# Performance work log

Measured on AMD Instinct MI355X. Metric: run time of the kernel, lower is better.

The kernel has to match this reference:

```python
"""Hybrid decoder trunk: DEPTH layers of a macaron block with two parallel causal token mixers.

Per layer (pre-RMSNorm everywhere):
  x <- x + 1/2 * SwiGLU_1(RMSNorm(x))
  h  = RMSNorm(x)
  one combined projection of h -> [q | k | v | forget logits | rnn x-branch | rnn gate-branch | merge gate A | merge gate R]
  A: forgetting attention (FoX): per-head QK-RMSNorm, logits q.k/sqrt(d) + (c_t - c_s), c = cumsum(log sigmoid(f)), causal, no RoPE
  R: Griffin recurrent branch: causal depthwise conv (width 4) -> RG-LRU (associative scan) * GeLU(gate branch)
  each branch projected to D_MODEL, merged by per-channel sigmoid gates from h, then one output projection
  x <- x + W_out(sig(gA)*yA + sig(gR)*yR)
  x <- x + 1/2 * SwiGLU_2(RMSNorm(x))
Input  x: (BATCH, SEQ, D_MODEL) float32; all weights stacked with a leading DEPTH axis.
Output:   (BATCH, SEQ, D_MODEL).
"""
import jax, jax.numpy as jnp
from jax import lax

D_MODEL = 1024
BATCH = 2
SEQ = 16384
DEPTH = 4

N_HEADS = 8
HEAD_DIM = 128
D_ATTN = N_HEADS * HEAD_DIM
Q_BLOCK = 128
FORGET_BIAS = 2.0
D_RNN = D_MODEL
N_RNN_BLOCKS = 16
RNN_BLOCK = D_RNN // N_RNN_BLOCKS
CONV_WIDTH = 4
LRU_C = 8.0
D_FF = 2816
NORM_EPS = 1e-6

SPLIT_POINTS = (
    D_ATTN,
    2 * D_ATTN,
    3 * D_ATTN,
    3 * D_ATTN + N_HEADS,
    3 * D_ATTN + N_HEADS + D_RNN,
    3 * D_ATTN + N_HEADS + 2 * D_RNN,
    3 * D_ATTN + N_HEADS + 2 * D_RNN + D_MODEL,
)
N_IN = 3 * D_ATTN + N_HEADS + 2 * D_RNN + 2 * D_MODEL


def rms_norm(x, g):
    xf = x.astype(jnp.float32)
    y = xf * lax.rsqrt(jnp.mean(xf * xf, axis=-1, keepdims=True) + NORM_EPS)
    return (y * g.astype(jnp.float32)).astype(x.dtype)


def swiglu(x, w_gate, w_up, w_down):
    return (jax.nn.silu(x @ w_gate) * (x @ w_up)) @ w_down


def forgetting_attention(q, k, v, log_f):
    """q,k,v: (B,S,H,hd); log_f: (B,S,H) float32. Returns (B,S,H*hd)."""
    B, S = q.shape[0], q.shape[1]
    nb = S // Q_BLOCK
    scale = HEAD_DIM ** -0.5
    c = jnp.cumsum(log_f, axis=1).transpose(0, 2, 1)
    q = q.transpose(0, 2, 1, 3)
    k = k.transpose(0, 2, 1, 3)
    v = v.transpose(0, 2, 1, 3)
    qb = q.reshape(B, N_HEADS, nb, Q_BLOCK, HEAD_DIM).transpose(2, 0, 1, 3, 4)
    cb = c.reshape(B, N_HEADS, nb, Q_BLOCK).transpose(2, 0, 1, 3)
    k_pos = jnp.arange(S)

    def one_block(args):
        q_i, c_i, i = args
        s = jnp.einsum('bhqd,bhkd->bhqk', q_i, k).astype(jnp.float32) * scale
        s = s + (c_i[..., :, None] - c[:, :, None, :])
        q_pos = i * Q_BLOCK + jnp.arange(Q_BLOCK)
        mask = k_pos[None, :] <= q_pos[:, None]
        s = jnp.where(mask, s, -jnp.inf)
        p = jax.nn.softmax(s, axis=-1)
        return jnp.einsum('bhqk,bhkd->bhqd', p.astype(v.dtype), v)

    out = lax.map(one_block, (qb, cb, jnp.arange(nb)))
    return out.transpose(1, 0, 3, 2, 4).reshape(B, S, D_ATTN)


def causal_depthwise_conv(x, w, b):
    """x: (B,S,C); w: (CONV_WIDTH,C); b: (C,). y_t = b + sum_k w[k] x_{t-(CONV_WIDTH-1)+k}."""
    S = x.shape[1]
    xp = jnp.pad(x, ((0, 0), (CONV_WIDTH - 1, 0), (0, 0)))
    y = b
    for tap in range(CONV_WIDTH):
        y = y + xp[:, tap:tap + S, :] * w[tap]
    return y


def block_diag_linear(x, w, b):
    """x: (B,S,D_RNN); w: (N_RNN_BLOCKS,RNN_BLOCK,RNN_BLOCK); b: (D_RNN,)."""
    B, S = x.shape[0], x.shape[1]
    xb = x.reshape(B, S, N_RNN_BLOCKS, RNN_BLOCK)
    return jnp.einsum('bsnc,ncd->bsnd', xb, w).reshape(B, S, D_RNN) + b


def rg_lru(x, w_a, b_a, w_x, b_x, lam):
    """Real-gated linear recurrent unit over positions. x: (B,S,D_RNN)."""
    xf = x.astype(jnp.float32)
    r = jax.nn.sigmoid(block_diag_linear(x, w_a, b_a).astype(jnp.float32))
    i = jax.nn.sigmoid(block_diag_linear(x, w_x, b_x).astype(jnp.float32))
    log_a = -LRU_C * r * jax.nn.softplus(-lam.astype(jnp.float32))
    a = jnp.exp(log_a)
    u = jnp.sqrt(-jnp.expm1(2.0 * log_a)) * (i * xf)

    def combine(left, right):
        a1, b1 = left
        a2, b2 = right
        return a1 * a2, a2 * b1 + b2

    _, h = lax.associative_scan(combine, (a, u), axis=1)
    return h.astype(x.dtype)


def setup_inputs(seed: int = 0) -> dict:
    key = jax.random.key(seed)
    ks = jax.random.split(key, 24)
    L, D, F = DEPTH, D_MODEL, D_FF
    nrm = lambda k, shape, fan_in: jax.random.normal(k, shape, jnp.float32) * (fan_in ** -0.5)
    gain = lambda k, shape: 1.0 + 0.02 * jax.random.normal(k, shape, jnp.float32)
    bias = lambda k, shape: 0.02 * jax.random.normal(k, shape, jnp.float32)

    x = jax.random.normal(ks[0], (BATCH, SEQ, D), jnp.float32)
    b_in = bias(ks[6], (L, N_IN))
    b_in = b_in.at[:, SPLIT_POINTS[2]:SPLIT_POINTS[3]].add(FORGET_BIAS)
    u = jax.random.uniform(ks[15], (L, D_RNN), jnp.float32, 0.9, 0.999)
    lru_lambda = jnp.log(u) - jnp.log1p(-u)
    return {
        "x": x,
        "ffn1_norm": gain(ks[1], (L, D)),
        "ffn1_w_gate": nrm(ks[2], (L, D, F), D),
        "ffn1_w_up": nrm(ks[3], (L, D, F), D),
        "ffn1_w_down": nrm(ks[4], (L, F, D), F),
        "mix_norm": gain(ks[5], (L, D)),
        "w_in": nrm(ks[7], (L, D, N_IN), D),
        "b_in": b_in,
        "q_norm": gain(ks[8], (L, HEAD_DIM)),
        "k_norm": gain(ks[9], (L, HEAD_DIM)),
        "conv_w": nrm(ks[10], (L, CONV_WIDTH, D_RNN), CONV_WIDTH),
        "conv_b": bias(ks[11], (L, D_RNN)),
        "lru_w_a": nrm(ks[12], (L, N_RNN_BLOCKS, RNN_BLOCK, RNN_BLOCK), RNN_BLOCK),
        "lru_b_a": bias(ks[13], (L, D_RNN)),
        "lru_w_x": nrm(ks[14], (L, N_RNN_BLOCKS, RNN_BLOCK, RNN_BLOCK), RNN_BLOCK),
        "lru_b_x": bias(ks[16], (L, D_RNN)),
        "lru_lambda": lru_lambda,
        "w_o_attn": nrm(ks[17], (L, D_ATTN, D), D_ATTN),
        "w_o_rnn": nrm(ks[18], (L, D_RNN, D), D_RNN),
        "w_out": nrm(ks[19], (L, D, D), D),
        "ffn2_norm": gain(ks[20], (L, D)),
        "ffn2_w_gate": nrm(ks[21], (L, D, F), D),
        "ffn2_w_up": nrm(ks[22], (L, D, F), D),
        "ffn2_w_down": nrm(ks[23], (L, F, D), F),
    }


def reference(x, ffn1_norm, ffn1_w_gate, ffn1_w_up, ffn1_w_down, mix_norm, w_in, b_in,
              q_norm, k_norm, conv_w, conv_b, lru_w_a, lru_b_a, lru_w_x, lru_b_x, lru_lambda,
              w_o_attn, w_o_rnn, w_out, ffn2_norm, ffn2_w_gate, ffn2_w_up, ffn2_w_down):
    B, S = x.shape[0], x.shape[1]
    for l in range(DEPTH):
        x = x + 0.5 * swiglu(rms_norm(x, ffn1_norm[l]), ffn1_w_gate[l], ffn1_w_up[l], ffn1_w_down[l])

        h = rms_norm(x, mix_norm[l])
        proj = h @ w_in[l] + b_in[l]
        q, k, v, f_logit, xr, gr, g_attn, g_rnn = jnp.split(proj, SPLIT_POINTS, axis=-1)

        q = rms_norm(q.reshape(B, S, N_HEADS, HEAD_DIM), q_norm[l])
        k = rms_norm(k.reshape(B, S, N_HEADS, HEAD_DIM), k_norm[l])
        v = v.reshape(B, S, N_HEADS, HEAD_DIM)
        log_f = jax.nn.log_sigmoid(f_logit.astype(jnp.float32))
        y_attn = forgetting_attention(q, k, v, log_f) @ w_o_attn[l]

        xr = causal_depthwise_conv(xr, conv_w[l], conv_b[l])
        yr = rg_lru(xr, lru_w_a[l], lru_b_a[l], lru_w_x[l], lru_b_x[l], lru_lambda[l]) * jax.nn.gelu(gr)
        y_rnn = yr @ w_o_rnn[l]

        merged = jax.nn.sigmoid(g_attn) * y_attn + jax.nn.sigmoid(g_rnn) * y_rnn
        x = x + merged @ w_out[l]

        x = x + 0.5 * swiglu(rms_norm(x, ffn2_norm[l]), ffn2_w_gate[l], ffn2_w_up[l], ffn2_w_down[l])
    return x
```

## Files before the change

kernel.hip:

```cpp
#include <hip/hip_runtime.h>
#include <hip/hip_cooperative_groups.h>
#include <cstdio>
#include <cstdint>
namespace cg = cooperative_groups;

#define DEVI __device__ __forceinline__
typedef unsigned short bf16_t;
typedef short bf16x8 __attribute__((ext_vector_type(8)));
typedef short s16x4 __attribute__((ext_vector_type(4)));
typedef float f32x4 __attribute__((ext_vector_type(4)));
typedef float f32x16 __attribute__((ext_vector_type(16)));
typedef unsigned u32x4 __attribute__((ext_vector_type(4)));
typedef unsigned u32x2 __attribute__((ext_vector_type(2)));

constexpr int T_TOK = 32768, SEQ = 16384, DM = 1024, DFF = 2816, NIN = 7176, NINP = 7168, DEPTH = 4;
constexpr size_t UNIT = (size_t)T_TOK * DM * 2;
constexpr size_t WS_WIN = 8 * UNIT;
constexpr size_t WS_WOA = WS_WIN + (size_t)NINP * DM * 2;
constexpr size_t WS_WOR = WS_WOA + (size_t)DM * DM * 2;
constexpr size_t WS_WOUT = WS_WOR + (size_t)DM * DM * 2;
constexpr size_t WS_LRU = WS_WOUT + (size_t)DM * DM * 2;
constexpr size_t WS_LOGF = WS_LRU + 16 * 128 * 64 * 2;
constexpr size_t WS_CS = WS_LOGF + (size_t)T_TOK * 8 * 4;
constexpr size_t WS_JLO = WS_CS + (size_t)16 * SEQ * 4;
constexpr size_t WS_AGGA = WS_JLO + 4096;
constexpr size_t WS_AGGH = WS_AGGA + (size_t)2 * 128 * 1024 * 4;
constexpr size_t WS_CARRY = WS_AGGH + (size_t)2 * 128 * 1024 * 4;
constexpr size_t WS_BAR = WS_CARRY + (size_t)2 * 128 * 1024 * 4;
constexpr size_t WS_END = WS_BAR + 16384;
constexpr size_t FFW_GU = 4 * UNIT;
constexpr size_t FFW_D = FFW_GU + (size_t)2 * DFF * DM * 2;
constexpr int LDS_BAR = 147456;
constexpr int LDS_BYTES = LDS_BAR + 16;
#ifndef REPEAT_MASK
#define REPEAT_MASK 0x0
#endif
#ifndef SYNC_REPS
#define SYNC_REPS 1
#endif

DEVI unsigned cvtpk(float lo, float hi) { unsigned r; asm volatile("v_cvt_pk_bf16_f32 %0, %1, %2" : "=v"(r) : "v"(lo), "v"(hi)); return r; }
DEVI float bflo(unsigned w) { return __uint_as_float(w << 16); }
DEVI float bfhi(unsigned w) { return __uint_as_float(w & 0xffff0000u); }
DEVI float sigmoidf_(float x) { return __builtin_amdgcn_rcpf(1.f + __expf(-x)); }
DEVI int ltid(int wv) { int t = (wv << 6) | (int)__builtin_amdgcn_mbcnt_hi(~0u, __builtin_amdgcn_mbcnt_lo(~0u, 0u)); asm volatile("" : "+v"(t)); return t; }
DEVI int lbid() { int t = blockIdx.x; asm volatile("" : "+s"(t)); return t; }
DEVI int lgrid() { int t = gridDim.x; asm volatile("" : "+s"(t)); return t; }
template <int CTRL> DEVI float dpp(float x) { return __builtin_bit_cast(float, __builtin_amdgcn_mov_dpp(__builtin_bit_cast(int, x), CTRL, 0xf, 0xf, true)); }
template <int CTRL> DEVI unsigned dppu(unsigned x) { return (unsigned)__builtin_amdgcn_mov_dpp((int)x, CTRL, 0xf, 0xf, true); }
DEVI float xrow16_sum(float x) {
    auto s = __builtin_amdgcn_permlane16_swap(__float_as_uint(x), __float_as_uint(x), false, false);
    x = __uint_as_float(s[0]) + __uint_as_float(s[1]);
    auto t = __builtin_amdgcn_permlane32_swap(__float_as_uint(x), __float_as_uint(x), false, false);
    return __uint_as_float(t[0]) + __uint_as_float(t[1]);
}
DEVI float xrow16_max(float x) {
    auto s = __builtin_amdgcn_permlane16_swap(__float_as_uint(x), __float_as_uint(x), false, false);
    x = fmaxf(__uint_as_float(s[0]), __uint_as_float(s[1]));
    auto t = __builtin_amdgcn_permlane32_swap(__float_as_uint(x), __float_as_uint(x), false, false);
    return fmaxf(__uint_as_float(t[0]), __uint_as_float(t[1]));
}
DEVI float wave_sum(float v) { v += dpp<0xB1>(v); v += dpp<0x4E>(v); v += dpp<0x124>(v); v += dpp<0x128>(v); return xrow16_sum(v); }
DEVI float wave_max(float v) { v = fmaxf(v, dpp<0xB1>(v)); v = fmaxf(v, dpp<0x4E>(v)); v = fmaxf(v, dpp<0x124>(v)); v = fmaxf(v, dpp<0x128>(v)); return xrow16_max(v); }


#define XB_TMO      128
#define XB_XCNT(j)  (256  + 64 * (j))
#define XB_XSUB(j)  (1280 + 64 * (j))
#define XB_XGEN(j)  (2304 + 64 * (j))
#define XB_TOP      3328
#define XB_TOPGEN   3392
#define XCD_BAR_WORDS 3456
#define XB_SPIN_CAP (1u << 20)
#define LAS __attribute__((address_space(3)))
DEVI unsigned xb_ld(unsigned* p)              { return __hip_atomic_load(p, __ATOMIC_RELAXED, __HIP_MEMORY_SCOPE_AGENT); }
DEVI unsigned xb_add(unsigned* p, unsigned v) { return __hip_atomic_fetch_add(p, v, __ATOMIC_RELAXED, __HIP_MEMORY_SCOPE_AGENT); }
DEVI unsigned xb_xcc_id() { return (unsigned)__builtin_amdgcn_s_getreg((3 << 11) | 20) & 0xFu; }
#define XB_SPIN(cond, bar) do { unsigned _sp = 0; while (cond) { __builtin_amdgcn_s_sleep(1); \
    if ((++_sp & 255u) == 0u) { if (xb_ld(&(bar)[XB_TMO])) break; if (_sp > XB_SPIN_CAP) { atomicAdd(&(bar)[XB_TMO], 1u); break; } } } } while (0)
struct XcdBarrier { unsigned* bar; unsigned x; volatile LAS unsigned* st; };
DEVI XcdBarrier xcd_barrier_post(unsigned* bar, volatile LAS unsigned* st, int wv) {
    XcdBarrier b; b.bar = bar; b.x = xb_xcc_id(); b.st = st;
// ... 37 lines not shown
            XB_SPIN(xb_ld(&bar[XB_XGEN(b.x)]) == gen, bar);
            __builtin_amdgcn_fence(__ATOMIC_ACQUIRE, "agent");
            asm volatile("s_waitcnt vmcnt(0)" ::: "memory");
        }
    }
    __syncthreads();
}

namespace pg8 {
#define PG8_LAS __attribute__((address_space(3)))
constexpr int BM = 256, BK = 64, HALF = 128, HTB = HALF * BK * 2, STAGE_BYTES = 8 * HTB, NXCD = 8, WGM = 8;
__host__ __device__ __forceinline__ int lds_byte(int r, int c) { const int st = (r >> 4) * 2 + (c >> 5), rr = r & 15, cc = c & 31, ob = rr * 64 + cc * 2; return st * 1024 + (ob ^ (((ob >> 9) & 1) << 5)); }
__host__ __device__ __forceinline__ void stage_rc(int b, int& R, int& C) { const int st = b / 1024, sb = b % 1024, swz = sb ^ (((sb >> 9) & 1) << 5); R = (st >> 1) * 16 + swz / 64; C = (st & 1) * 32 + (swz % 64) / 2; }
struct Unit { int pm, pn; };
__host__ __device__ __forceinline__ int perm32(int rho) { const int n = rho >> 4, i = rho & 15; return 8 * (i >> 2) + 4 * n + (i & 3); }
struct Gemm { const bf16_t* A; const bf16_t* Bt; int M, N, K; const bf16_t* A2; int lda; };
struct StaticOrder {
    int nM, nN, nwg, G, c;
    __device__ void init(int M, int N, int G_, int c_) { nM = M / BM; nN = N / BM; nwg = nM * nN; G = G_; c = c_; }
    __device__ bool next(int i, Unit& u) const {
        const long L = (long)i * G + c; if (L >= nwg) return false;
        int wgid = (int)L; { const int q = nwg / NXCD, r = nwg % NXCD, xcd = wgid % NXCD, off = wgid / NXCD; wgid = (xcd < r ? xcd * (q + 1) : r * (q + 1) + (xcd - r) * q) + off; }
        const int nig = WGM * nN, gid = wgid / nig, fm = gid * WGM, gsz = (nM - fm) < WGM ? (nM - fm) : WGM;
        u.pm = fm + ((wgid % nig) % gsz); u.pn = (wgid % nig) / gsz; return true;
    }
};
template <class Epi, class Sched>
__device__ __forceinline__ void gemm_phase(PG8_LAS unsigned char* lds, const Gemm g, const Sched& S, const Epi& E, int wv) {
    const int tid = ltid(wv), wid = __builtin_amdgcn_readfirstlane(tid >> 6), lane = tid & 63, wr = wid >> 2, wc = wid & 3, fr = lane & 15, fq = lane >> 4;
    const int K = g.K, nt = K / BK;
    unsigned voffA[2], voffB[2];
    const int lda = g.lda;
#pragma unroll
    for (int i = 0; i < 2; ++i) { int R, C; stage_rc(tid * 16 + i * 8192, R, C); const int Rb = Epi::ADJ ? (64 * (R >> 5) + perm32(R & 31)) : (Epi::PERM ? ((R & ~31) + perm32(R & 31)) : R);
        voffA[i] = (unsigned)(R * lda + C) * 2u; voffB[i] = (unsigned)(Rb * K + C) * 2u; }
    const size_t kstep = (size_t)(BK * 2);
    const size_t hstepA = (size_t)HALF * lda * 2, hstep = (size_t)HALF * K * 2;
    const size_t tstepA = 2 * hstepA, tstep = 2 * hstep;
    const size_t hb = Epi::ADJ ? (size_t)32 * K * 2 : hstep;
    constexpr bool SPLIT = Epi::SPLIT;
    const int ksp = nt >> 1;
    const unsigned ldsw = (unsigned)wid * 1024u;
    const int aoff = lds_byte(wr * 64 + fr, fq * 8), boff = lds_byte(wc * 32 + fr, fq * 8);
#define PG8_SA(b, h) (((b) * 2 + (h)) * HTB)
#define PG8_SB(b, h) ((4 + (b) * 2 + (h)) * HTB)
#define PG8_STAGE(bufoff, gbase, voff) do { _Pragma("unroll") for (int _i = 0; _i < 2; ++_i) \
        __builtin_amdgcn_global_load_lds((const unsigned*)((const char*)(gbase) + (voff)[_i]), (PG8_LAS unsigned*)(lds + (bufoff) + ldsw + _i * 8192), 16, 0, 0); } while (0)
#define PG8_LDA(dst, b, h) do { _Pragma("unroll") for (int m = 0; m < 4; ++m) _Pragma("unroll") for (int k = 0; k < 2; ++k) dst[m][k] = *(const PG8_LAS bf16x8*)(lds + PG8_SA(b, h) + aoff + m * 2048 + k * 1024); } while (0)
#define PG8_LDB(dst, b, h) do { _Pragma("unroll") for (int n = 0; n < 2; ++n) _Pragma("unroll") for (int k = 0; k < 2; ++k) dst[n][k] = *(const PG8_LAS bf16x8*)(lds + PG8_SB(b, h) + boff + n * 2048 + k * 1024); } while (0)
#define PG8_MMA(ai, bj, At, Bt) do { __builtin_amdgcn_s_setprio(1); _Pragma("unroll") for (int m = 0; m < 4; ++m) _Pragma("unroll") for (int n = 0; n < 2; ++n) _Pragma("unroll") for (int k = 0; k < 2; ++k) \
        acc[ai][bj][m][n] = __builtin_amdgcn_mfma_f32_16x16x32_bf16(Bt[n][k], At[m][k], acc[ai][bj][m][n], 0, 0, 0); __builtin_amdgcn_s_setprio(0); } while (0)
#define PG8_WAIT_V(n) asm volatile("s_waitcnt vmcnt(" #n ")" ::: "memory")
#define PG8_WAIT_L(n) asm volatile("s_waitcnt lgkmcnt(" #n ")" ::: "memory")
#define PG8_BAR __builtin_amdgcn_s_barrier()
#define PG8_SCHED __builtin_amdgcn_sched_barrier(0)
    Unit cur, nxt; int ui = 0;
    if (!S.next(0, cur)) return;
    f32x4 acc[2][2][4][2];
#pragma unroll
    for (int a = 0; a < 2; ++a)
#pragma unroll
        for (int b = 0; b < 2; ++b)
#pragma unroll
            for (int m = 0; m < 4; ++m)
#pragma unroll
                for (int n = 0; n < 2; ++n) acc[a][b][m][n] = (f32x4){0.f, 0.f, 0.f, 0.f};
    bf16x8 At[4][2], B0[2][2], B1[2][2];
    const char* cA = (const char*)g.A + (size_t)cur.pm * tstepA; const char* cB = (const char*)g.Bt + (size_t)cur.pn * tstep;
    const long dA2 = SPLIT ? ((const char*)g.A2 - (const char*)g.A) - (long)ksp * (long)kstep : 0l;
    PG8_STAGE(PG8_SB(0, 0), cB, voffB); PG8_STAGE(PG8_SA(0, 0), cA, voffA); PG8_STAGE(PG8_SB(0, 1), cB + hb, voffB); PG8_STAGE(PG8_SA(0, 1), cA + hstepA, voffA);
    if (wr == 1) PG8_BAR;
    PG8_WAIT_V(4); PG8_BAR;
    PG8_STAGE(PG8_SB(1, 0), cB + kstep, voffB); PG8_STAGE(PG8_SA(1, 0), cA + kstep, voffA); PG8_STAGE(PG8_SB(1, 1), cB + hb + kstep, voffB);
    PG8_WAIT_V(6); PG8_BAR;
    for (;;) {
        const bool has_next = S.next(ui + 1, nxt);
        const char* nA = has_next ? (const char*)g.A + (size_t)nxt.pm * tstepA : cA; const char* nB = has_next ? (const char*)g.Bt + (size_t)nxt.pn * tstep : cB;
        for (int t = 0; t < nt; t += 2) {
            const bool last = (t == nt - 2);
            if constexpr (Epi::MID) { if (t == ksp) E.mid(acc, cur, wr, wc, fr, fq); }
            const char* a1 = cA + (size_t)(t + 1) * kstep + ((SPLIT && t >= ksp) ? dA2 : 0l);
            const char* a2 = last ? nA : cA + (size_t)(t + 2) * kstep + ((SPLIT && t + 2 >= ksp) ? dA2 : 0l); const char* b2 = last ? nB : cB + (size_t)(t + 2) * kstep;
            const char* a3 = a2 + kstep; const char* b3 = b2 + kstep;
            PG8_LDB(B0, 0, 0); PG8_SCHED; PG8_LDA(At, 0, 0); PG8_STAGE(PG8_SA(1, 1), a1 + hstepA, voffA);
            PG8_WAIT_L(8); PG8_BAR; PG8_WAIT_L(0); PG8_MMA(0, 0, At, B0); PG8_BAR; PG8_SCHED;
            PG8_LDB(B1, 0, 1); PG8_STAGE(PG8_SB(0, 0), b2, voffB);
            PG8_BAR; PG8_WAIT_L(0); PG8_MMA(0, 1, At, B1); PG8_BAR;
            PG8_LDA(At, 0, 1); PG8_STAGE(PG8_SA(0, 0), a2, voffA);
            PG8_BAR; PG8_WAIT_L(0); PG8_MMA(1, 0, At, B0); PG8_BAR; PG8_SCHED;
            PG8_STAGE(PG8_SB(0, 1), b2 + hb, voffB);
            PG8_WAIT_V(6); PG8_BAR; PG8_MMA(1, 1, At, B1); PG8_BAR;
            PG8_LDB(B0, 1, 0); PG8_SCHED; PG8_LDA(At, 1, 0); PG8_STAGE(PG8_SA(0, 1), a2 + hstepA, voffA);
            PG8_WAIT_L(8); PG8_BAR; PG8_WAIT_L(0); PG8_MMA(0, 0, At, B0); PG8_BAR; PG8_SCHED;
            PG8_LDB(B1, 1, 1); PG8_STAGE(PG8_SB(1, 0), b3, voffB);
            PG8_BAR; PG8_WAIT_L(0); PG8_MMA(0, 1, At, B1); PG8_BAR;
            PG8_LDA(At, 1, 1); PG8_STAGE(PG8_SA(1, 0), a3, voffA);
            PG8_BAR; PG8_WAIT_L(0); PG8_MMA(1, 0, At, B0); PG8_BAR; PG8_SCHED;
            PG8_STAGE(PG8_SB(1, 1), b3 + hb, voffB);
            PG8_WAIT_V(6); PG8_BAR; PG8_MMA(1, 1, At, B1); PG8_BAR;
        }
        E(acc, cur, wr, wc, fr, fq);
        if (!has_next) break;
#pragma unroll
        for (int a = 0; a < 2; ++a)
#pragma unroll
            for (int b = 0; b < 2; ++b)
#pragma unroll
                for (int m = 0; m < 4; ++m)
#pragma unroll
                    for (int n = 0; n < 2; ++n) acc[a][b][m][n] = (f32x4){0.f, 0.f, 0.f, 0.f};
        cur = nxt; cA = nA; cB = nB; ++ui;
    }
    PG8_WAIT_V(0);
    if (wr == 0) PG8_BAR;
    PG8_BAR;
#undef PG8_SA
#undef PG8_SB
#undef PG8_STAGE
#undef PG8_LDA
#undef PG8_LDB
#undef PG8_MMA
#undef PG8_WAIT_V
#undef PG8_WAIT_L
#undef PG8_BAR
#undef PG8_SCHED
}
}

typedef f32x4 (&AccRef)[2][2][4][2];

struct EpiUp {
    static constexpr bool PERM = true, SPLIT = false, MID = false, ADJ = false;
    bf16_t* Hm;
    DEVI void operator()(AccRef acc, const pg8::Unit& u, int wr, int wc, int fr, int fq) const {
        const int row0 = u.pm * 256 + wr * 64 + fr, col = u.pn * 128 + wc * 32 + 8 * fq;
#pragma unroll
        for (int ai = 0; ai < 2; ++ai)
#pragma unroll
            for (int m = 0; m < 4; ++m) { bf16_t* rowp = Hm + (size_t)(row0 + ai * 128 + m * 16) * DFF + col; float h[8];
#pragma unroll
                for (int j = 0; j < 8; ++j) { const float gt = acc[ai][0][m][j >> 2][j & 3], up = acc[ai][1][m][j >> 2][j & 3]; h[j] = gt * sigmoidf_(gt) * up; }
                u32x4 w; w.x = cvtpk(h[0], h[1]); w.y = cvtpk(h[2], h[3]); w.z = cvtpk(h[4], h[5]); w.w = cvtpk(h[6], h[7]); __builtin_nontemporal_store(w, (u32x4*)rowp); }
    }
};
struct EpiRes {
    static constexpr bool PERM = false, SPLIT = false, MID = false, ADJ = false;
    const float* base; float* out; float alpha;
    DEVI void operator()(AccRef acc, const pg8::Unit& u, int wr, int wc, int fr, int fq) const {
        unsigned o = (unsigned)((u.pm * 256 + wr * 64 + fr) * DM + u.pn * 256 + wc * 32 + 4 * fq) * 4u;
        const bool lo = fr < 8;
        unsigned os = (unsigned)((u.pm * 256 + wr * 64 + (fr & 7)) * DM + u.pn * 256 + wc * 32 + 4 * fq) * 4u + (lo ? 0u : 64u);
#pragma unroll
        for (int ai = 0; ai < 2; ++ai) {
            asm volatile("" : "+v"(o), "+v"(os));
            f32x4 b[4][2][2];
#pragma unroll
            for (int m = 0; m < 4; ++m)
#pragma unroll
                for (int bj = 0; bj < 2; ++bj)
#pragma unroll
                    for (int n = 0; n < 2; ++n) b[m][bj][n] = *(const f32x4*)((const char*)base + o + (unsigned)(m * 16 * DM * 4 + bj * 512 + n * 64));
#pragma unroll
            for (int m = 0; m < 4; ++m)
#pragma unroll
                for (int bj = 0; bj < 2; ++bj) { const f32x4 d0 = b[m][bj][0] + alpha * acc[ai][bj][m][0], d1 = b[m][bj][1] + alpha * acc[ai][bj][m][1];
                    f32x4 t0, t1;
#pragma unroll
                    for (int i = 0; i < 4; ++i) { t0[i] = dpp<0x128>(d0[i]); t1[i] = dpp<0x128>(d1[i]); }
                    const f32x4 sa = lo ? d0 : t1, sb = lo ? t0 : d1;
                    const unsigned oo = os + (unsigned)(m * 16 * DM * 4 + bj * 512);
                    *(f32x4*)((char*)out + oo) = sa; *(f32x4*)((char*)out + oo + 8u * DM * 4u) = sb; }
            o += 128u * DM * 4u; os += 128u * DM * 4u; }
    }
};
struct EpiInProj {
    static constexpr bool PERM = true, SPLIT = false, MID = false, ADJ = true;
    unsigned char* ws; const float* bias; const float* qg; const float* kg; float* Pt;
    DEVI void operator()(AccRef acc, const pg8::Unit& u, int wr, int wc, int fr, int fq) const {
        const int sel = u.pn >> 2; bf16_t* dst = (bf16_t*)(ws + (size_t)(sel + 1) * UNIT);
        const int tcol = wc * 64 + 8 * fq, bcol0 = u.pn * 256 + tcol + (u.pn >= 12 ? 8 : 0);
#pragma unroll
        for (int bj = 0; bj < 2; ++bj)
#pragma unroll
            for (int n = 0; n < 2; ++n) { const f32x4 bv = *(const f32x4*)(bias + bcol0 + bj * 32 + n * 4);
#pragma unroll
                for (int ai = 0; ai < 2; ++ai)
#pragma unroll
                    for (int m = 0; m < 4; ++m) acc[ai][bj][m][n] += bv; }
        if (u.pn < 8) {
#pragma unroll
            for (int ai = 0; ai < 2; ++ai)
#pragma unroll
                for (int m = 0; m < 4; ++m) { float s = 0.f;
#pragma unroll
                    for (int bj = 0; bj < 2; ++bj) { const f32x4 a = acc[ai][bj][m][0], b = acc[ai][bj][m][1];
                        s += (a[0] * a[0] + a[1] * a[1]) + (a[2] * a[2] + a[3] * a[3]) + (b[0] * b[0] + b[1] * b[1]) + (b[2] * b[2] + b[3] * b[3]); }
                    s = xrow16_sum(s);
                    if (fq == 0) Pt[(ai * 128 + wr * 64 + m * 16 + fr) * 4 + wc] = s; }
            asm volatile("s_waitcnt lgkmcnt(0)" ::: "memory"); __builtin_amdgcn_s_barrier(); asm volatile("" ::: "memory");
            const float* gsrc = (u.pn < 4 ? qg : kg) + (wc & 1) * 64 + 8 * fq;
            const f32x4 g00 = *(const f32x4*)gsrc, g01 = *(const f32x4*)(gsrc + 4), g10 = *(const f32x4*)(gsrc + 32), g11 = *(const f32x4*)(gsrc + 36);
#pragma unroll
            for (int ai = 0; ai < 2; ++ai)
#pragma unroll
                for (int m = 0; m < 4; ++m) { const float* pp = Pt + (ai * 128 + wr * 64 + m * 16 + fr) * 4 + (wc & 2);
                    const float rstd = __builtin_amdgcn_rsqf((pp[0] + pp[1]) * (1.f / 128.f) + 1e-6f);
                    acc[ai][0][m][0] *= g00 * rstd; acc[ai][0][m][1] *= g01 * rstd; acc[ai][1][m][0] *= g10 * rstd; acc[ai][1][m][1] *= g11 * rstd; }
        }
        const bool lo = fr < 8;
        bf16_t* sp = dst + (size_t)(u.pm * 256 + wr * 64 + (fr & 7)) * DM + (u.pn & 3) * 256 + tcol + (lo ? 0 : 32);
#pragma unroll
        for (int ai = 0; ai < 2; ++ai)
#pragma unroll
            for (int m = 0; m < 4; ++m) { bf16_t* rowp = sp + (size_t)(ai * 128 + m * 16) * DM;
                const f32x4 a0 = acc[ai][0][m][0], a1 = acc[ai][0][m][1], b0 = acc[ai][1][m][0], b1 = acc[ai][1][m][1];
                const u32x4 w0 = {cvtpk(a0[0], a0[1]), cvtpk(a0[2], a0[3]), cvtpk(a1[0], a1[1]), cvtpk(a1[2], a1[3])}, w1 = {cvtpk(b0[0], b0[1]), cvtpk(b0[2], b0[3]), cvtpk(b1[0], b1[1]), cvtpk(b1[2], b1[3])};
                u32x4 t0, t1;
#pragma unroll
                for (int i = 0; i < 4; ++i) { t0[i] = dppu<0x128>(w0[i]); t1[i] = dppu<0x128>(w1[i]); }
                const u32x4 sa = lo ? w0 : t1, sb = lo ? t0 : w1;
                __builtin_nontemporal_store(sa, (u32x4*)rowp); __builtin_nontemporal_store(sb, (u32x4*)(rowp + 8 * DM)); }
    }
};
struct EpiMergeF {
    static constexpr bool PERM = true, SPLIT = true, MID = true, ADJ = false;
    const bf16_t* gA; const bf16_t* gR; bf16_t* out;
    DEVI void mid(AccRef acc, const pg8::Unit& u, int wr, int wc, int fr, int fq) const {
        unsigned o = (unsigned)((u.pm * 256 + wr * 64 + fr) * DM + u.pn * 256 + wc * 32 + 8 * fq) * 2u;
#pragma unroll
        for (int ai = 0; ai < 2; ++ai) {
            asm volatile("" : "+v"(o));
            u32x4 ga[4][2], gr[4][2];
#pragma unroll
            for (int m = 0; m < 4; ++m)
#pragma unroll
                for (int bj = 0; bj < 2; ++bj) { ga[m][bj] = *(const u32x4*)((const char*)gA + o + (unsigned)(m * 16 * DM * 2 + bj * 256)); gr[m][bj] = *(const u32x4*)((const char*)gR + o + (unsigned)(m * 16 * DM * 2 + bj * 256)); }
#pragma unroll
            for (int m = 0; m < 4; ++m)
#pragma unroll
                for (int bj = 0; bj < 2; ++bj) { const u32x4 a = ga[m][bj], r = gr[m][bj];
                    const float av[8] = {bflo(a.x), bfhi(a.x), bflo(a.y), bfhi(a.y), bflo(a.z), bfhi(a.z), bflo(a.w), bfhi(a.w)};
                    const float rv[8] = {bflo(r.x), bfhi(r.x), bflo(r.y), bfhi(r.y), bflo(r.z), bfhi(r.z), bflo(r.w), bfhi(r.w)};
#pragma unroll
                    for (int j = 0; j < 8; ++j) { const float q = (1.f + __expf(-rv[j])) * __builtin_amdgcn_rcpf(1.f + __expf(-av[j])); acc[ai][bj][m][j >> 2][j & 3] *= q; } }
            o += 128u * DM * 2u; }
    }
    DEVI void operator()(AccRef acc, const pg8::Unit& u, int wr, int wc, int fr, int fq) const {
        unsigned o = (unsigned)((u.pm * 256 + wr * 64 + fr) * DM + u.pn * 256 + wc * 32 + 8 * fq) * 2u;
#pragma unroll
        for (int ai = 0; ai < 2; ++ai) {
            asm volatile("" : "+v"(o));
            u32x4 gr[4][2];
#pragma unroll
            for (int m = 0; m < 4; ++m)
#pragma unroll
                for (int bj = 0; bj < 2; ++bj) gr[m][bj] = *(const u32x4*)((const char*)gR + o + (unsigned)(m * 16 * DM * 2 + bj * 256));
#pragma unroll
            for (int m = 0; m < 4; ++m)
// ... 269 lines not shown
    for (int job = j0; job < 352 + 176; job += jstride) {
        if (job < 352) { const int vt = job >> 2, kg = job & 3; cvt_tile<4>(ColGU{wg, (long)((const char*)wu - (const char*)wg)}, DFF, kg * 256, Wgu, DM, vt * 64, tile, wv); }
        else { const int j = job - 352, vt = j / 11, kg = j % 11; cvt_tile<4>(ColLin{wd}, DM, kg * 256, Wd, DFF, vt * 64, tile, wv); }
    }
}
DEVI void cvt_mix_phase(const float* win, const float* woa, const float* wor, const float* wout, const float* lwa, const float* lwx, unsigned char* ws, char* lds, int wv) {
    float* tile = (float*)(lds + 32768);
    for (int job = lbid(); job < 448 + 192 + 32; job += lgrid()) {
        if (job < 448) { const int vt = job >> 2, kg = job & 3; cvt_tile<4>(ColIn{win}, NIN, kg * 256, (bf16_t*)(ws + WS_WIN), DM, vt * 64, tile, wv); }
        else if (job < 448 + 192) { const int j = job - 448, m = j >> 6, jj = j & 63, vt = jj >> 2, kg = jj & 3;
            const float* src = m == 0 ? woa : (m == 1 ? wor : wout);
            if (m < 2) cvt_tile<4>(ColLin{src}, DM, kg * 256, (bf16_t*)(ws + WS_WOA) + m * DM, 2 * DM, vt * 64, tile, wv);
            else cvt_tile<4>(ColLin{src}, DM, kg * 256, (bf16_t*)(ws + WS_WOUT), DM, vt * 64, tile, wv); }
        else { const int j = job - 448 - 192, gate = j >> 4, n = j & 15; const float* src = (gate ? lwx : lwa) + n * 4096;
            cvt_tile<1>(ColLin{src}, 64, 0, (bf16_t*)(ws + WS_LRU) + n * 8192 + gate * 4096, 64, 0, tile, wv); }
    }
}

DEVI void post_inproj_phase(const float* logf, float* cs, int* jlo, const float* qg, const float* kg, bf16_t* Qb, bf16_t* Kb, char* lds, int wv) {
    const int tid = ltid(wv), lane = tid & 63, wave = tid >> 6;
    if (lbid() < 16) {
        const int bh = lbid(), b = bh >> 3, h = bh & 7;
#define PADI(e) ((e) + ((e) >> 5))
        float* cL = (float*)lds;
        double* wt = (double*)(lds + 69632);
        float* sm = (float*)(lds + 69632 + 64);
        const float* lf = logf + (size_t)bh * SEQ + (size_t)tid * 32;
        float vals[32]; double tot = 0.0;
#pragma unroll
        for (int i = 0; i < 32; i += 4) { const f32x4 v4 = *(const f32x4*)(lf + i); vals[i] = v4[0]; vals[i + 1] = v4[1]; vals[i + 2] = v4[2]; vals[i + 3] = v4[3]; }
#pragma unroll
        for (int i = 0; i < 32; ++i) tot += (double)vals[i];
        double* dt = (double*)(lds + 69632 + 128);
        dt[tid] = tot;
        if (wave == 0) { float gq = fmaxf(fabsf(qg[lane]), fabsf(qg[lane + 64])), gk = fmaxf(fabsf(kg[lane]), fabsf(kg[lane + 64]));
            gq = wave_max(gq); gk = wave_max(gk);
            if (lane == 0) sm[0] = 2.f * 11.313708499f * gq * gk; }
        __syncthreads();
        if (tid < 8) { double a_ = 0.0; for (int i = 0; i < 64; ++i) a_ += dt[tid * 64 + i]; wt[tid] = a_; }
        __syncthreads();
        double run = 0.0; for (int w = 0; w < wave; ++w) run += wt[w];
        for (int i = 0; i < lane; ++i) run += dt[wave * 64 + i];
#pragma unroll
        for (int i = 0; i < 32; ++i) { run += (double)vals[i]; cL[tid * 33 + i] = (float)run; }
        __syncthreads();
#pragma unroll 4
        for (int j = 0; j < 32; ++j) { const int e = j * 512 + tid; cs[(size_t)bh * SEQ + e] = -cL[PADI(e)] * 11.313708499f; }
        if (tid < 64) {
            const int P0 = tid * 256, nj = P0 / 64; const float cP = cL[PADI(P0)], thr = -(104.f + sm[0]);
            int lo = 0, hi = nj;
            while (lo < hi) { const int mid = (lo + hi) >> 1; if (cP - cL[PADI(64 * mid + 63)] >= thr) hi = mid; else lo = mid + 1; }
            jlo[bh * 64 + tid] = lo;
        }
        __syncthreads();
    }
}

DEVI void rnn_local_phase(const bf16_t* xr, const float* convw, const float* convb, const bf16_t* lruT, const float* ba, const float* bx, const float* lam,
                          bf16_t* hloc, bf16_t* pcum, float* aggA, float* aggH, char* lds, int wv) {
    const int tid = ltid(wv), lane = tid & 63, wave = __builtin_amdgcn_readfirstlane(tid >> 6);
    bf16_t* xcb = (bf16_t*)lds;
    float* xcf = (float*)(lds + 18432);
    float* aL = xcf + 128 * 65;
    float* uL = aL + 128 * 65;
    float* segA = uL + 128 * 65;
    float* segH = segA + 512;
    float* cwL = segH + 512;
    const int G = lgrid(), bid = lbid(), ns = G >> 4;
    if (ns == 0 || bid >= ns * 16) return;
    const int cb = bid & 15, slot = bid >> 4, ch0 = cb * 64;
    if (tid < 320) cwL[tid] = tid < 256 ? convw[(tid >> 6) * 1024 + ch0 + (tid & 63)] : convb[ch0 + (tid & 63)];
    const int l16 = lane & 15, q4 = lane >> 4;
    bf16_t* WtL = (bf16_t*)(cwL + 320);
    { const bf16_t* Wt = lruT + cb * 8192;
#pragma unroll
// ... 89 lines not shown
            const float hv[8] = {bflo(hw[q].x), bfhi(hw[q].x), bflo(hw[q].y), bfhi(hw[q].y), bflo(hw[q].z), bfhi(hw[q].z), bflo(hw[q].w), bfhi(hw[q].w)};
            const float pv[8] = {bflo(pw[q].x), bfhi(pw[q].x), bflo(pw[q].y), bfhi(pw[q].y), bflo(pw[q].z), bfhi(pw[q].z), bflo(pw[q].w), bfhi(pw[q].w)};
            const float gv[8] = {bflo(gw[q].x), bfhi(gw[q].x), bflo(gw[q].y), bfhi(gw[q].y), bflo(gw[q].z), bfhi(gw[q].z), bflo(gw[q].w), bfhi(gw[q].w)};
            const float cv[8] = {c0[q][0], c0[q][1], c0[q][2], c0[q][3], c1[q][0], c1[q][1], c1[q][2], c1[q][3]};
            float y[8];
#pragma unroll
            for (int i = 0; i < 8; ++i) { const float x = gv[i], z = 1.5957691216f * (x + 0.044715f * x * x * x); y[i] = (hv[i] + pv[i] * cv[i]) * x * sigmoidf_(z); }
            u32x4 o = {cvtpk(y[0], y[1]), cvtpk(y[2], y[3]), cvtpk(y[4], y[5]), cvtpk(y[6], y[7])};
            *(u32x4*)(gr_yr + idx * 8) = o; }
    }
}

struct Args { const float* in[24]; float* out; unsigned char* ws; int ph_lo, ph_hi; };
enum { I_X = 0, I_F1N, I_F1G, I_F1U, I_F1D, I_MIXN, I_WIN, I_BIN, I_QN, I_KN, I_CW, I_CB, I_LWA, I_LBA, I_LWX, I_LBX, I_LAM, I_WOA, I_WOR, I_WOUT, I_F2N, I_F2G, I_F2U, I_F2D };

__global__ void __launch_bounds__(512, 2) fwd_mega(Args a) {
    extern __shared__ __attribute__((aligned(16))) unsigned char lds[];
    cg::grid_group grid = cg::this_grid();
    char* ldc = (char*)lds; PG8_LAS unsigned char* ldl = (PG8_LAS unsigned char*)lds;
    const int wv = __builtin_amdgcn_readfirstlane((int)(threadIdx.x >> 6));
    if (threadIdx.x < 4) ((LAS unsigned*)(lds + LDS_BAR))[threadIdx.x] = 0u;
    __syncthreads();
    (void)xcd_barrier_post((unsigned*)(a.ws + WS_BAR), (volatile LAS unsigned*)(lds + LDS_BAR), wv);
#define GBAR() do { XcdBarrier xb_; xb_.bar = (unsigned*)(ws + WS_BAR); xb_.x = xb_xcc_id(); xb_.st = (volatile LAS unsigned*)(lds + LDS_BAR); xcd_barrier(xb_, wv); } while (0)
    for (int ph = a.ph_lo; ph < a.ph_hi; ++ph) {
        const int G = lgrid(), bid = lbid();
        int zi = 0; asm volatile("" : "+s"(zi));
#define IN(i) a.in[(i) + zi]
        unsigned char* ws = a.ws; float* xo = a.out;
        asm volatile("" : "+s"(ws), "+s"(xo));
        bf16_t* U0 = (bf16_t*)ws; bf16_t* U1 = (bf16_t*)(ws + UNIT); bf16_t* U2 = (bf16_t*)(ws + 2 * UNIT); bf16_t* U3 = (bf16_t*)(ws + 3 * UNIT);
        bf16_t* U4 = (bf16_t*)(ws + 4 * UNIT); bf16_t* U5 = (bf16_t*)(ws + 5 * UNIT); bf16_t* U6 = (bf16_t*)(ws + 6 * UNIT); bf16_t* U7 = (bf16_t*)(ws + 7 * UNIT);
        const int l = ph >> 4, p = ph & 15;
        if (p == 11) continue;
        const size_t oF = (size_t)l * DM * DFF;
#ifdef ONLY
        if (p != ONLY) continue;
#endif
        for (int rep = 0; rep < (((REPEAT_MASK >> p) & 1) ? 2 : 1); ++rep) {
        if (rep) GBAR();
        switch (p) {
        case 0: {
            cvt_ffn_phase(IN(I_F1G) + oF, IN(I_F1U) + oF, IN(I_F1D) + oF, ws, ldc, bid, G, wv);
            norm_phase(l == 0 ? IN(I_X) : xo, IN(I_F1N) + l * DM, U0, nullptr, nullptr, nullptr, ldc, wv);
        } break;
        case 13:
            norm_phase(xo, IN(I_F2N) + l * DM, U0, nullptr, nullptr, nullptr, ldc, wv);
            break;
        case 1: case 14: {
            pg8::Gemm g{U0, (const bf16_t*)(ws + FFW_GU), T_TOK, 2 * DFF, DM, nullptr, DM}; pg8::StaticOrder S; S.init(T_TOK, 2 * DFF, G, bid);
            EpiUp E{U1}; pg8::gemm_phase(ldl, g, S, E, wv);
        } break;
        case 2: case 15: {
            pg8::Gemm g{U1, (const bf16_t*)(ws + FFW_D), T_TOK, DM, DFF, nullptr, DFF}; pg8::StaticOrder S; S.init(T_TOK, DM, G, bid);
            EpiRes E{(l == 0 && p == 2) ? IN(I_X) : xo, xo, 0.5f}; pg8::gemm_phase(ldl, g, S, E, wv);
        } break;
        case 3: {
            cvt_mix_phase(IN(I_WIN) + (size_t)l * DM * NIN, IN(I_WOA) + (size_t)l * DM * DM, IN(I_WOR) + (size_t)l * DM * DM, IN(I_WOUT) + (size_t)l * DM * DM,
                          IN(I_LWA) + (size_t)l * 65536, IN(I_LWX) + (size_t)l * 65536, ws, ldc, wv);
            norm_phase(xo, IN(I_MIXN) + l * DM, U0, IN(I_WIN) + (size_t)l * DM * NIN, IN(I_BIN) + (size_t)l * NIN + 3072, (float*)(ws + WS_LOGF), ldc, wv);
        } break;
        case 4: {
            pg8::Gemm g{U0, (const bf16_t*)(ws + WS_WIN), T_TOK, NINP, DM, nullptr, DM}; pg8::StaticOrder S; S.init(T_TOK, NINP, G, bid);
            EpiInProj E{ws, IN(I_BIN) + (size_t)l * NIN, IN(I_QN) + l * 128, IN(I_KN) + l * 128, (float*)(ldc + 131072)}; pg8::gemm_phase(ldl, g, S, E, wv);
        } break;
        case 5:
            post_inproj_phase((const float*)(ws + WS_LOGF), (float*)(ws + WS_CS), (int*)(ws + WS_JLO), IN(I_QN) + l * 128, IN(I_KN) + l * 128, U1, U2, ldc, wv);
            break;
        case 6:
            att::phase(U1, U2, U3, U0, (const float*)(ws + WS_CS), (const int*)(ws + WS_JLO), ldc, wv);
            break;
        case 7:
            rnn_local_phase(U4, IN(I_CW) + l * 4096, IN(I_CB) + l * 1024, (const bf16_t*)(ws + WS_LRU), IN(I_LBA) + l * 1024, IN(I_LBX) + l * 1024, IN(I_LAM) + l * 1024,
                            U2, U3, (float*)(ws + WS_AGGA), (float*)(ws + WS_AGGH), ldc, wv);
            break;
        case 8:
            if (bid < 4 || G < 8) rnn_carry_phase((const float*)(ws + WS_AGGA), (const float*)(ws + WS_AGGH), (float*)(ws + WS_CARRY), wv);
            if (G < 8) cvt_ffn_phase(IN(I_F2G) + oF, IN(I_F2U) + oF, IN(I_F2D) + oF, ws, ldc, bid, G, wv);
            else if (bid >= 4) cvt_ffn_phase(IN(I_F2G) + oF, IN(I_F2U) + oF, IN(I_F2D) + oF, ws, ldc, bid - 4, G - 4, wv);
            break;
        case 9:
            rnn_fix_phase(U2, U3, (const float*)(ws + WS_CARRY), U5, wv);
            break;
        case 10: {
            pg8::Gemm g{U0, (const bf16_t*)(ws + WS_WOA), T_TOK, DM, 2 * DM, U5, DM}; pg8::StaticOrder S; S.init(T_TOK, DM, G, bid);
            EpiMergeF E{U6, U7, U2}; pg8::gemm_phase(ldl, g, S, E, wv);
        } break;
        case 12: {
            pg8::Gemm g{U2, (const bf16_t*)(ws + WS_WOUT), T_TOK, DM, DM, nullptr, DM}; pg8::StaticOrder S; S.init(T_TOK, DM, G, bid);
            EpiRes E{xo, xo, 1.0f}; pg8::gemm_phase(ldl, g, S, E, wv);
        } break;
        }
        }
        if (ph + 1 < a.ph_hi) { if (ph == a.ph_lo) grid.sync(); else for (int sr_ = 0; sr_ < SYNC_REPS; ++sr_) GBAR(); }
    }
}

extern "C" void kernel_launch(void* const* d_in, const int* in_sizes, int n_in, void* d_out, int out_size, void* d_ws, size_t ws_size, hipStream_t stream) {
    static int grid_blocks = 0;
    if (grid_blocks == 0) {
        if (n_in != 24 || ws_size < WS_END) { fprintf(stderr, "kernel_launch: unexpected n_in %d / ws_size %zu (need %zu)\n", n_in, ws_size, (size_t)WS_END); grid_blocks = -1; return; }
// ... 18 lines not shown
```

Before: 9.431 ms.

## Merge post-inproj phase into in-projection phase and simplify QK-norm epilogue

```diff
diff --git a/kernel.hip b/kernel.hip
--- a/kernel.hip
+++ b/kernel.hip
@@ -47,7 +47,6 @@
 DEVI int lbid() { int t = blockIdx.x; asm volatile("" : "+s"(t)); return t; }
 DEVI int lgrid() { int t = gridDim.x; asm volatile("" : "+s"(t)); return t; }
 template <int CTRL> DEVI float dpp(float x) { return __builtin_bit_cast(float, __builtin_amdgcn_mov_dpp(__builtin_bit_cast(int, x), CTRL, 0xf, 0xf, true)); }
-template <int CTRL> DEVI unsigned dppu(unsigned x) { return (unsigned)__builtin_amdgcn_mov_dpp((int)x, CTRL, 0xf, 0xf, true); }
 DEVI float xrow16_sum(float x) {
     auto s = __builtin_amdgcn_permlane16_swap(__float_as_uint(x), __float_as_uint(x), false, false);
     x = __uint_as_float(s[0]) + __uint_as_float(s[1]);
@@ -151,12 +150,11 @@
     unsigned voffA[2], voffB[2];
     const int lda = g.lda;
 #pragma unroll
-    for (int i = 0; i < 2; ++i) { int R, C; stage_rc(tid * 16 + i * 8192, R, C); const int Rb = Epi::ADJ ? (64 * (R >> 5) + perm32(R & 31)) : (Epi::PERM ? ((R & ~31) + perm32(R & 31)) : R);
+    for (int i = 0; i < 2; ++i) { int R, C; stage_rc(tid * 16 + i * 8192, R, C); const int Rb = Epi::PERM ? ((R & ~31) + perm32(R & 31)) : R;
         voffA[i] = (unsigned)(R * lda + C) * 2u; voffB[i] = (unsigned)(Rb * K + C) * 2u; }
     const size_t kstep = (size_t)(BK * 2);
     const size_t hstepA = (size_t)HALF * lda * 2, hstep = (size_t)HALF * K * 2;
     const size_t tstepA = 2 * hstepA, tstep = 2 * hstep;
-    const size_t hb = Epi::ADJ ? (size_t)32 * K * 2 : hstep;
     constexpr bool SPLIT = Epi::SPLIT;
     const int ksp = nt >> 1;
     const unsigned ldsw = (unsigned)wid * 1024u;
@@ -187,10 +185,10 @@
     bf16x8 At[4][2], B0[2][2], B1[2][2];
     const char* cA = (const char*)g.A + (size_t)cur.pm * tstepA; const char* cB = (const char*)g.Bt + (size_t)cur.pn * tstep;
     const long dA2 = SPLIT ? ((const char*)g.A2 - (const char*)g.A) - (long)ksp * (long)kstep : 0l;
-    PG8_STAGE(PG8_SB(0, 0), cB, voffB); PG8_STAGE(PG8_SA(0, 0), cA, voffA); PG8_STAGE(PG8_SB(0, 1), cB + hb, voffB); PG8_STAGE(PG8_SA(0, 1), cA + hstepA, voffA);
+    PG8_STAGE(PG8_SB(0, 0), cB, voffB); PG8_STAGE(PG8_SA(0, 0), cA, voffA); PG8_STAGE(PG8_SB(0, 1), cB + hstep, voffB); PG8_STAGE(PG8_SA(0, 1), cA + hstepA, voffA);
     if (wr == 1) PG8_BAR;
     PG8_WAIT_V(4); PG8_BAR;
-    PG8_STAGE(PG8_SB(1, 0), cB + kstep, voffB); PG8_STAGE(PG8_SA(1, 0), cA + kstep, voffA); PG8_STAGE(PG8_SB(1, 1), cB + hb + kstep, voffB);
+    PG8_STAGE(PG8_SB(1, 0), cB + kstep, voffB); PG8_STAGE(PG8_SA(1, 0), cA + kstep, voffA); PG8_STAGE(PG8_SB(1, 1), cB + hstep + kstep, voffB);
     PG8_WAIT_V(6); PG8_BAR;
     for (;;) {
         const bool has_next = S.next(ui + 1, nxt);
@@ -207,7 +205,7 @@
             PG8_BAR; PG8_WAIT_L(0); PG8_MMA(0, 1, At, B1); PG8_BAR;
             PG8_LDA(At, 0, 1); PG8_STAGE(PG8_SA(0, 0), a2, voffA);
             PG8_BAR; PG8_WAIT_L(0); PG8_MMA(1, 0, At, B0); PG8_BAR; PG8_SCHED;
-            PG8_STAGE(PG8_SB(0, 1), b2 + hb, voffB);
+            PG8_STAGE(PG8_SB(0, 1), b2 + hstep, voffB);
             PG8_WAIT_V(6); PG8_BAR; PG8_MMA(1, 1, At, B1); PG8_BAR;
             PG8_LDB(B0, 1, 0); PG8_SCHED; PG8_LDA(At, 1, 0); PG8_STAGE(PG8_SA(0, 1), a2 + hstepA, voffA);
             PG8_WAIT_L(8); PG8_BAR; PG8_WAIT_L(0); PG8_MMA(0, 0, At, B0); PG8_BAR; PG8_SCHED;
@@ -215,7 +213,7 @@
             PG8_BAR; PG8_WAIT_L(0); PG8_MMA(0, 1, At, B1); PG8_BAR;
             PG8_LDA(At, 1, 1); PG8_STAGE(PG8_SA(1, 0), a3, voffA);
             PG8_BAR; PG8_WAIT_L(0); PG8_MMA(1, 0, At, B0); PG8_BAR; PG8_SCHED;
-            PG8_STAGE(PG8_SB(1, 1), b3 + hb, voffB);
+            PG8_STAGE(PG8_SB(1, 1), b3 + hstep, voffB);
             PG8_WAIT_V(6); PG8_BAR; PG8_MMA(1, 1, At, B1); PG8_BAR;
         }
         E(acc, cur, wr, wc, fr, fq);
@@ -249,7 +247,7 @@
 typedef f32x4 (&AccRef)[2][2][4][2];
 
 struct EpiUp {
-    static constexpr bool PERM = true, SPLIT = false, MID = false, ADJ = false;
+    static constexpr bool PERM = true, SPLIT = false, MID = false;
     bf16_t* Hm;
     DEVI void operator()(AccRef acc, const pg8::Unit& u, int wr, int wc, int fr, int fq) const {
         const int row0 = u.pm * 256 + wr * 64 + fr, col = u.pn * 128 + wc * 32 + 8 * fq;
@@ -263,7 +261,7 @@
     }
 };
 struct EpiRes {
-    static constexpr bool PERM = false, SPLIT = false, MID = false, ADJ = false;
+    static constexpr bool PERM = false, SPLIT = false, MID = false;
     const float* base; float* out; float alpha;
     DEVI void operator()(AccRef acc, const pg8::Unit& u, int wr, int wc, int fr, int fq) const {
         unsigned o = (unsigned)((u.pm * 256 + wr * 64 + fr) * DM + u.pn * 256 + wc * 32 + 4 * fq) * 4u;
@@ -293,15 +291,15 @@
     }
 };
 struct EpiInProj {
-    static constexpr bool PERM = true, SPLIT = false, MID = false, ADJ = true;
+    static constexpr bool PERM = true, SPLIT = false, MID = false;
     unsigned char* ws; const float* bias; const float* qg; const float* kg; float* Pt;
     DEVI void operator()(AccRef acc, const pg8::Unit& u, int wr, int wc, int fr, int fq) const {
         const int sel = u.pn >> 2; bf16_t* dst = (bf16_t*)(ws + (size_t)(sel + 1) * UNIT);
-        const int tcol = wc * 64 + 8 * fq, bcol0 = u.pn * 256 + tcol + (u.pn >= 12 ? 8 : 0);
+        const int row0 = u.pm * 256 + wr * 64 + fr, col0 = (u.pn & 3) * 256 + wc * 32 + 8 * fq, bcol0 = u.pn * 256 + wc * 32 + 8 * fq + (u.pn >= 12 ? 8 : 0);
 #pragma unroll
         for (int bj = 0; bj < 2; ++bj)
 #pragma unroll
-            for (int n = 0; n < 2; ++n) { const f32x4 bv = *(const f32x4*)(bias + bcol0 + bj * 32 + n * 4);
+            for (int n = 0; n < 2; ++n) { const f32x4 bv = *(const f32x4*)(bias + bcol0 + bj * 128 + n * 4);
 #pragma unroll
                 for (int ai = 0; ai < 2; ++ai)
 #pragma unroll
@@ -310,39 +308,34 @@
 #pragma unroll
             for (int ai = 0; ai < 2; ++ai)
 #pragma unroll
-                for (int m = 0; m < 4; ++m) { float s = 0.f;
+                for (int m = 0; m < 4; ++m)
 #pragma unroll
                     for (int bj = 0; bj < 2; ++bj) { const f32x4 a = acc[ai][bj][m][0], b = acc[ai][bj][m][1];
-                        s += (a[0] * a[0] + a[1] * a[1]) + (a[2] * a[2] + a[3] * a[3]) + (b[0] * b[0] + b[1] * b[1]) + (b[2] * b[2] + b[3] * b[3]); }
-                    s = xrow16_sum(s);
-                    if (fq == 0) Pt[(ai * 128 + wr * 64 + m * 16 + fr) * 4 + wc] = s; }
+                        float s = (a[0] * a[0] + a[1] * a[1]) + (a[2] * a[2] + a[3] * a[3]) + (b[0] * b[0] + b[1] * b[1]) + (b[2] * b[2] + b[3] * b[3]);
+                        s = xrow16_sum(s);
+                        if (fq == 0) Pt[((ai * 128 + wr * 64 + m * 16 + fr) * 2 + bj) * 4 + wc] = s; }
             asm volatile("s_waitcnt lgkmcnt(0)" ::: "memory"); __builtin_amdgcn_s_barrier(); asm volatile("" ::: "memory");
-            const float* gsrc = (u.pn < 4 ? qg : kg) + (wc & 1) * 64 + 8 * fq;
-            const f32x4 g00 = *(const f32x4*)gsrc, g01 = *(const f32x4*)(gsrc + 4), g10 = *(const f32x4*)(gsrc + 32), g11 = *(const f32x4*)(gsrc + 36);
+            const float* gsrc = (u.pn < 4 ? qg : kg) + wc * 32 + 8 * fq; const f32x4 g0 = *(const f32x4*)gsrc, g1 = *(const f32x4*)(gsrc + 4);
 #pragma unroll
             for (int ai = 0; ai < 2; ++ai)
 #pragma unroll
-                for (int m = 0; m < 4; ++m) { const float* pp = Pt + (ai * 128 + wr * 64 + m * 16 + fr) * 4 + (wc & 2);
-                    const float rstd = __builtin_amdgcn_rsqf((pp[0] + pp[1]) * (1.f / 128.f) + 1e-6f);
-                    acc[ai][0][m][0] *= g00 * rstd; acc[ai][0][m][1] *= g01 * rstd; acc[ai][1][m][0] *= g10 * rstd; acc[ai][1][m][1] *= g11 * rstd; }
-        }
-        const bool lo = fr < 8;
-        bf16_t* sp = dst + (size_t)(u.pm * 256 + wr * 64 + (fr & 7)) * DM + (u.pn & 3) * 256 + tcol + (lo ? 0 : 32);
+                for (int m = 0; m < 4; ++m)
+#pragma unroll
+                    for (int bj = 0; bj < 2; ++bj) { const f32x4 p = *(const f32x4*)(Pt + ((ai * 128 + wr * 64 + m * 16 + fr) * 2 + bj) * 4);
+                        const float rstd = __builtin_amdgcn_rsqf(((p[0] + p[1]) + (p[2] + p[3])) * (1.f / 128.f) + 1e-6f);
+                        acc[ai][bj][m][0] *= g0 * rstd; acc[ai][bj][m][1] *= g1 * rstd; }
+        }
 #pragma unroll
         for (int ai = 0; ai < 2; ++ai)
 #pragma unroll
-            for (int m = 0; m < 4; ++m) { bf16_t* rowp = sp + (size_t)(ai * 128 + m * 16) * DM;
-                const f32x4 a0 = acc[ai][0][m][0], a1 = acc[ai][0][m][1], b0 = acc[ai][1][m][0], b1 = acc[ai][1][m][1];
-                const u32x4 w0 = {cvtpk(a0[0], a0[1]), cvtpk(a0[2], a0[3]), cvtpk(a1[0], a1[1]), cvtpk(a1[2], a1[3])}, w1 = {cvtpk(b0[0], b0[1]), cvtpk(b0[2], b0[3]), cvtpk(b1[0], b1[1]), cvtpk(b1[2], b1[3])};
-                u32x4 t0, t1;
-#pragma unroll
-                for (int i = 0; i < 4; ++i) { t0[i] = dppu<0x128>(w0[i]); t1[i] = dppu<0x128>(w1[i]); }
-                const u32x4 sa = lo ? w0 : t1, sb = lo ? t0 : w1;
-                __builtin_nontemporal_store(sa, (u32x4*)rowp); __builtin_nontemporal_store(sb, (u32x4*)(rowp + 8 * DM)); }
+            for (int m = 0; m < 4; ++m) { bf16_t* rowp = dst + (size_t)(row0 + ai * 128 + m * 16) * DM + col0;
+#pragma unroll
+                for (int bj = 0; bj < 2; ++bj) { const f32x4 v0 = acc[ai][bj][m][0], v1 = acc[ai][bj][m][1];
+                    u32x4 w; w.x = cvtpk(v0[0], v0[1]); w.y = cvtpk(v0[2], v0[3]); w.z = cvtpk(v1[0], v1[1]); w.w = cvtpk(v1[2], v1[3]); __builtin_nontemporal_store(w, (u32x4*)(rowp + bj * 128)); } }
     }
 };
 struct EpiMergeF {
-    static constexpr bool PERM = true, SPLIT = true, MID = true, ADJ = false;
+    static constexpr bool PERM = true, SPLIT = true, MID = true;
     const bf16_t* gA; const bf16_t* gR; bf16_t* out;
     DEVI void mid(AccRef acc, const pg8::Unit& u, int wr, int wc, int fr, int fq) const {
         unsigned o = (unsigned)((u.pm * 256 + wr * 64 + fr) * DM + u.pn * 256 + wc * 32 + 8 * fq) * 2u;
@@ -678,15 +671,27 @@
 #pragma unroll
         for (int i = 0; i < 32; ++i) tot += (double)vals[i];
         double* dt = (double*)(lds + 69632 + 128);
+        double* g1 = dt + 512;
+        double* g2 = g1 + 64;
         dt[tid] = tot;
         if (wave == 0) { float gq = fmaxf(fabsf(qg[lane]), fabsf(qg[lane + 64])), gk = fmaxf(fabsf(kg[lane]), fabsf(kg[lane + 64]));
             gq = wave_max(gq); gk = wave_max(gk);
             if (lane == 0) sm[0] = 2.f * 11.313708499f * gq * gk; }
         __syncthreads();
-        if (tid < 8) { double a_ = 0.0; for (int i = 0; i < 64; ++i) a_ += dt[tid * 64 + i]; wt[tid] = a_; }
+        if (tid < 64) { double a_ = 0.0;
+#pragma unroll
+            for (int i = 0; i < 8; ++i) a_ += dt[tid * 8 + i];
+            g1[tid] = a_; }
         __syncthreads();
-        double run = 0.0; for (int w = 0; w < wave; ++w) run += wt[w];
-        for (int i = 0; i < lane; ++i) run += dt[wave * 64 + i];
+        if (tid < 8) { double a_ = 0.0;
+#pragma unroll
+            for (int i = 0; i < 8; ++i) a_ += g1[tid * 8 + i];
+            g2[tid] = a_; }
+        __syncthreads();
+        double run = 0.0;
+        { const int t2 = tid >> 6, t1 = (tid >> 3) & 7, t0 = tid & 7;
+#pragma unroll
+          for (int j = 0; j < 7; ++j) { const double a2 = g2[j], a1 = g1[t2 * 8 + j], a0 = dt[(tid >> 3) * 8 + j]; run += (j < t2 ? a2 : 0.0) + (j < t1 ? a1 : 0.0) + (j < t0 ? a0 : 0.0); } }
 #pragma unroll
         for (int i = 0; i < 32; ++i) { run += (double)vals[i]; cL[tid * 33 + i] = (float)run; }
         __syncthreads();
@@ -842,7 +847,7 @@
         bf16_t* U0 = (bf16_t*)ws; bf16_t* U1 = (bf16_t*)(ws + UNIT); bf16_t* U2 = (bf16_t*)(ws + 2 * UNIT); bf16_t* U3 = (bf16_t*)(ws + 3 * UNIT);
         bf16_t* U4 = (bf16_t*)(ws + 4 * UNIT); bf16_t* U5 = (bf16_t*)(ws + 5 * UNIT); bf16_t* U6 = (bf16_t*)(ws + 6 * UNIT); bf16_t* U7 = (bf16_t*)(ws + 7 * UNIT);
         const int l = ph >> 4, p = ph & 15;
-        if (p == 11) continue;
+        if (p == 5 || p == 11) continue;
         const size_t oF = (size_t)l * DM * DFF;
 #ifdef ONLY
         if (p != ONLY) continue;
@@ -871,12 +876,10 @@
             norm_phase(xo, IN(I_MIXN) + l * DM, U0, IN(I_WIN) + (size_t)l * DM * NIN, IN(I_BIN) + (size_t)l * NIN + 3072, (float*)(ws + WS_LOGF), ldc, wv);
         } break;
         case 4: {
+            post_inproj_phase((const float*)(ws + WS_LOGF), (float*)(ws + WS_CS), (int*)(ws + WS_JLO), IN(I_QN) + l * 128, IN(I_KN) + l * 128, U1, U2, ldc, wv);
             pg8::Gemm g{U0, (const bf16_t*)(ws + WS_WIN), T_TOK, NINP, DM, nullptr, DM}; pg8::StaticOrder S; S.init(T_TOK, NINP, G, bid);
             EpiInProj E{ws, IN(I_BIN) + (size_t)l * NIN, IN(I_QN) + l * 128, IN(I_KN) + l * 128, (float*)(ldc + 131072)}; pg8::gemm_phase(ldl, g, S, E, wv);
         } break;
-        case 5:
-            post_inproj_phase((const float*)(ws + WS_LOGF), (float*)(ws + WS_CS), (int*)(ws + WS_JLO), IN(I_QN) + l * 128, IN(I_KN) + l * 128, U1, U2, ldc, wv);
-            break;
         case 6:
             att::phase(U1, U2, U3, U0, (const float*)(ws + WS_CS), (const int*)(ws + WS_JLO), ldc, wv);
             break;
```

Result: no change. 9.367 ms, median of 2 (-0.7%).
